# Optimization experiments

Hardware: AMD Instinct MI355X
Metric: run time of the kernel (lower is better)

The kernel has to match this reference:

```python
"""Hybrid decoder layer: macaron SwiGLU FFN -> parallel gated token mixers (LongNet-style dilated sliding-window attention with T5 relative bias  ||  S5 diagonal complex state-space layer + GLU) -> macaron SwiGLU FFN -> final RMSNorm.

Inputs:  x (BATCH, SEQ, D_MODEL) float32, plus per-layer weights stacked on a leading DEPTH axis
         and one T5 relative-bias table (N_BUCKETS, N_ATTN_HEADS) shared by all layers.
Output:  (BATCH, SEQ, D_MODEL).
All token mixing is causal: position t only reads positions <= t.
"""
import math
import jax, jax.numpy as jnp
from jax import lax

D_MODEL = 1024
BATCH = 4
SEQ = 8192
DEPTH = 1

HEAD_DIM = 64
HEADS_PER_GROUP = 4
DILATED_GROUPS = ((128, 1), (512, 4), (2048, 16))
N_ATTN_GROUPS = len(DILATED_GROUPS)
N_ATTN_HEADS = N_ATTN_GROUPS * HEADS_PER_GROUP
ATTN_WIDTH = N_ATTN_HEADS * HEAD_DIM
ATTN_OUT_WIDTH = HEADS_PER_GROUP * HEAD_DIM
BLOCK = 128
N_BUCKETS = 32
MAX_DISTANCE = 2048
NEG_INF = -1e30
SSM_GROUP = 16
SSM_WIDTH = 512
SSM_GROUPS = SSM_WIDTH // SSM_GROUP
SSM_STATE = 64
DT_MIN = 1e-3
DT_MAX = 1e-1
D_FF = 2816
EPS = 1e-6
IN_WIDTH = 3 * ATTN_WIDTH + SSM_WIDTH + 2 * D_MODEL


def rms_norm(x, g):
    xf = x.astype(jnp.float32)
    y = xf * lax.rsqrt(jnp.mean(xf * xf, axis=-1, keepdims=True) + EPS)
    return (y * g.astype(jnp.float32)).astype(x.dtype)


def swiglu(h, w_gate, w_up, w_down):
    return (jax.nn.silu(h @ w_gate) * (h @ w_up)) @ w_down


def t5_bucket(dist):
    """Causal T5 bucket of a non-negative token distance (int32 array)."""
    max_exact = N_BUCKETS // 2
    d = jnp.maximum(dist, 1).astype(jnp.float32)
    large = max_exact + (jnp.log(d / max_exact) / math.log(MAX_DISTANCE / max_exact)
                         * (N_BUCKETS - max_exact)).astype(jnp.int32)
    large = jnp.minimum(large, N_BUCKETS - 1)
    return jnp.where(dist < max_exact, dist, large)


def dilated_group_attention(q, k, v, bias_table_g, window, dilation):
    """q,k,v: (B, L, H, Dh), q pre-scaled. Query t attends to t, t-d, t-2d, ... t-window.
    Keys are gathered by stride: the sequence is split into `dilation` residue subsequences,
    on each of which the pattern is a causal band of window//dilation steps, evaluated on
    128-query blocks against (previous block, current block).
    Returns o (B, L, H, Dh) float32 and log softmax-denominator lse (B, L, H)."""
    B, L, H, Dh = q.shape
    M = L // dilation
    n_steps = window // dilation
    nb = -(-M // BLOCK)
    Mp = nb * BLOCK

    def to_sub(t):
        t = t.reshape(B, M, dilation, H, Dh).transpose(0, 2, 1, 3, 4).reshape(B * dilation, M, H, Dh)
        t = jnp.pad(t, ((0, 0), (0, Mp - M), (0, 0), (0, 0)))
        return t.reshape(B * dilation, nb, BLOCK, H, Dh)

    def with_prev(t):
        prev = jnp.pad(t, ((0, 0), (1, 0), (0, 0), (0, 0), (0, 0)))[:, :-1]
        return jnp.concatenate([prev, t], axis=2)

    qs = to_sub(q).astype(jnp.float32)
    kb = with_prev(to_sub(k)).astype(jnp.float32)
    vb = with_prev(to_sub(v)).astype(jnp.float32)

    qi = jnp.arange(BLOCK)[:, None]
    kj = jnp.arange(2 * BLOCK)[None, :]
    steps = qi + BLOCK - kj
    band = (steps >= 0) & (steps <= n_steps)
    first_ok = (jnp.arange(nb)[:, None] > 0) | (kj >= BLOCK)
    mask = band[None] & first_ok[:, None, :]
    bucket = t5_bucket(jnp.maximum(steps, 0) * dilation)
    bias = bias_table_g.astype(jnp.float32)[bucket].transpose(2, 0, 1)

    logits = jnp.einsum('bnqhd,bnkhd->bhnqk', qs, kb) + bias[None, :, None]
    logits = jnp.where(mask[None, None], logits, NEG_INF)
    m = jnp.max(logits, axis=-1, keepdims=True)
    p = jnp.exp(logits - m)
    denom = jnp.sum(p, axis=-1)
    o = jnp.einsum('bhnqk,bnkhd->bnqhd', p, vb) / denom.transpose(0, 2, 3, 1)[..., None]
    lse = m[..., 0] + jnp.log(denom)

    o = o.reshape(B * dilation, Mp, H, Dh)[:, :M]
    o = o.reshape(B, dilation, M, H, Dh).transpose(0, 2, 1, 3, 4).reshape(B, L, H, Dh)
    lse = lse.transpose(0, 2, 3, 1).reshape(B * dilation, Mp, H)[:, :M]
    lse = lse.reshape(B, dilation, M, H).transpose(0, 2, 1, 3).reshape(B, L, H)
    return o, lse


def s5_mixer(u, a_re, a_im, log_dt, b_re, b_im, c_re, c_im, d_skip):
    """u: (B, L, SSM_WIDTH). Each group of 16 channels drives one 64-dim complex diagonal
    state (MIMO), ZOH discretised with a per-group step; y = Re(C s) + D u."""
    B, L, _ = u.shape
    uf = u.astype(jnp.float32).reshape(B, L, SSM_GROUPS, SSM_GROUP)
    lam_re = a_re.astype(jnp.float32)
    lam_im = a_im.astype(jnp.float32)
    dt = jnp.exp(log_dt.astype(jnp.float32))[:, None]
    mag = jnp.exp(lam_re * dt)
    ab_re = mag * jnp.cos(lam_im * dt)
    ab_im = mag * jnp.sin(lam_im * dt)
    den = lam_re * lam_re + lam_im * lam_im
    xr = ab_re - 1.0
    coef_re = (xr * lam_re + ab_im * lam_im) / den
    coef_im = (ab_im * lam_re - xr * lam_im) / den
    br = b_re.astype(jnp.float32)
    bi = b_im.astype(jnp.float32)
    bb_re = coef_re[..., None] * br - coef_im[..., None] * bi
    bb_im = coef_re[..., None] * bi + coef_im[..., None] * br
    bu_re = jnp.einsum('gnc,blgc->lbgn', bb_re, uf)
    bu_im = jnp.einsum('gnc,blgc->lbgn', bb_im, uf)
    a_seq_re = jnp.broadcast_to(ab_re[None, None], (L, 1, SSM_GROUPS, SSM_STATE))
    a_seq_im = jnp.broadcast_to(ab_im[None, None], (L, 1, SSM_GROUPS, SSM_STATE))

    def combine(left, right):
        al_re, al_im, bl_re, bl_im = left
        ar_re, ar_im, brr, bri = right
        return (al_re * ar_re - al_im * ar_im,
                al_re * ar_im + al_im * ar_re,
                ar_re * bl_re - ar_im * bl_im + brr,
                ar_re * bl_im + ar_im * bl_re + bri)

    _, _, s_re, s_im = lax.associative_scan(combine, (a_seq_re, a_seq_im, bu_re, bu_im), axis=0)
    y = (jnp.einsum('gcn,lbgn->blgc', c_re.astype(jnp.float32), s_re)
         - jnp.einsum('gcn,lbgn->blgc', c_im.astype(jnp.float32), s_im)
         + d_skip.astype(jnp.float32).reshape(SSM_GROUPS, SSM_GROUP) * uf)
    return y.reshape(B, L, SSM_WIDTH).astype(u.dtype)


def setup_inputs(seed: int = 0) -> dict:
    key = jax.random.key(seed)
    ks = iter(jax.random.split(key, 32))
    f32 = jnp.float32

    def nrm(shape, scale):
        return jax.random.normal(next(ks), shape, f32) * scale

    def gain(shape):
        return 1.0 + 0.05 * jax.random.normal(next(ks), shape, f32)

    L_ = DEPTH
    n_idx = jnp.arange(SSM_STATE, dtype=f32)
    return {
        "x": jax.random.normal(next(ks), (BATCH, SEQ, D_MODEL), f32),
        "ffn1_norm": gain((L_, D_MODEL)),
        "ffn1_w_gate": nrm((L_, D_MODEL, D_FF), D_MODEL ** -0.5),
        "ffn1_w_up": nrm((L_, D_MODEL, D_FF), D_MODEL ** -0.5),
        "ffn1_w_down": nrm((L_, D_FF, D_MODEL), D_FF ** -0.5),
        "mix_norm": gain((L_, D_MODEL)),
        "w_in": nrm((L_, D_MODEL, IN_WIDTH), D_MODEL ** -0.5),
        "gate_bias": nrm((L_, 2 * D_MODEL), 0.1),
        "rel_bias_table": nrm((N_BUCKETS, N_ATTN_HEADS), 0.5),
        "ssm_a_re": -0.5 + nrm((L_, SSM_GROUPS, SSM_STATE), 0.01),
        "ssm_a_im": math.pi * n_idx + nrm((L_, SSM_GROUPS, SSM_STATE), 0.01),
        "ssm_log_dt": jax.random.uniform(next(ks), (L_, SSM_GROUPS), f32,
                                         math.log(DT_MIN), math.log(DT_MAX)),
        "ssm_b_re": nrm((L_, SSM_GROUPS, SSM_STATE, SSM_GROUP), (2 * SSM_GROUP) ** -0.5),
        "ssm_b_im": nrm((L_, SSM_GROUPS, SSM_STATE, SSM_GROUP), (2 * SSM_GROUP) ** -0.5),
        "ssm_c_re": nrm((L_, SSM_GROUPS, SSM_GROUP, SSM_STATE), (2 * SSM_STATE) ** -0.5),
        "ssm_c_im": nrm((L_, SSM_GROUPS, SSM_GROUP, SSM_STATE), (2 * SSM_STATE) ** -0.5),
        "ssm_d": nrm((L_, SSM_WIDTH), 1.0),
        "ssm_w_glu": nrm((L_, SSM_WIDTH, 2 * SSM_WIDTH), SSM_WIDTH ** -0.5),
        "w_attn_branch": nrm((L_, ATTN_OUT_WIDTH, D_MODEL), ATTN_OUT_WIDTH ** -0.5),
        "w_ssm_branch": nrm((L_, SSM_WIDTH, D_MODEL), SSM_WIDTH ** -0.5),
        "w_out": nrm((L_, D_MODEL, D_MODEL), D_MODEL ** -0.5),
        "ffn2_norm": gain((L_, D_MODEL)),
        "ffn2_w_gate": nrm((L_, D_MODEL, D_FF), D_MODEL ** -0.5),
        "ffn2_w_up": nrm((L_, D_MODEL, D_FF), D_MODEL ** -0.5),
        "ffn2_w_down": nrm((L_, D_FF, D_MODEL), D_FF ** -0.5),
        "final_norm": gain((D_MODEL,)),
    }


def reference(x, ffn1_norm, ffn1_w_gate, ffn1_w_up, ffn1_w_down, mix_norm, w_in, gate_bias,
              rel_bias_table, ssm_a_re, ssm_a_im, ssm_log_dt, ssm_b_re, ssm_b_im, ssm_c_re,
              ssm_c_im, ssm_d, ssm_w_glu, w_attn_branch, w_ssm_branch, w_out, ffn2_norm,
              ffn2_w_gate, ffn2_w_up, ffn2_w_down, final_norm):
    B, L, _ = x.shape
    scale = HEAD_DIM ** -0.5
    for l in range(DEPTH):
        x = x + 0.5 * swiglu(rms_norm(x, ffn1_norm[l]), ffn1_w_gate[l], ffn1_w_up[l], ffn1_w_down[l])

        h = rms_norm(x, mix_norm[l])
        z = h @ w_in[l]
        c0 = ATTN_WIDTH
        q = z[..., :c0].reshape(B, L, N_ATTN_HEADS, HEAD_DIM) * scale
        k = z[..., c0:2 * c0].reshape(B, L, N_ATTN_HEADS, HEAD_DIM)
        v = z[..., 2 * c0:3 * c0].reshape(B, L, N_ATTN_HEADS, HEAD_DIM)
        c1 = 3 * c0
        u = z[..., c1:c1 + SSM_WIDTH]
        c2 = c1 + SSM_WIDTH
        g_attn = jax.nn.sigmoid(z[..., c2:c2 + D_MODEL] + gate_bias[l, :D_MODEL])
        g_ssm = jax.nn.sigmoid(z[..., c2 + D_MODEL:] + gate_bias[l, D_MODEL:])

        outs, lses = [], []
        for g, (window, dilation) in enumerate(DILATED_GROUPS):
            hs = slice(g * HEADS_PER_GROUP, (g + 1) * HEADS_PER_GROUP)
            o_g, lse_g = dilated_group_attention(q[:, :, hs], k[:, :, hs], v[:, :, hs],
                                                 rel_bias_table[:, hs], window, dilation)
            outs.append(o_g)
            lses.append(lse_g)
        o_stack = jnp.stack(outs, axis=2)
        w_grp = jax.nn.softmax(jnp.stack(lses, axis=2), axis=2)
        o_attn = jnp.sum(w_grp[..., None] * o_stack, axis=2).reshape(B, L, ATTN_OUT_WIDTH)
        y_attn = o_attn.astype(x.dtype) @ w_attn_branch[l]

        y_s = jax.nn.gelu(s5_mixer(u, ssm_a_re[l], ssm_a_im[l], ssm_log_dt[l], ssm_b_re[l],
                                   ssm_b_im[l], ssm_c_re[l], ssm_c_im[l], ssm_d[l]))
        glu = y_s @ ssm_w_glu[l]
        y_s = glu[..., :SSM_WIDTH] * jax.nn.sigmoid(glu[..., SSM_WIDTH:])
        y_ssm = y_s @ w_ssm_branch[l]

        x = x + (g_attn * y_attn + g_ssm * y_ssm) @ w_out[l]

        x = x + 0.5 * swiglu(rms_norm(x, ffn2_norm[l]), ffn2_w_gate[l], ffn2_w_up[l], ffn2_w_down[l])
    return rms_norm(x, final_norm)
```

## Files before the change

kernel.hip:

```cpp
#include <hip/hip_runtime.h>
#include <hip/hip_cooperative_groups.h>
#include <cstdio>
#include <cstdint>
#include <cmath>
namespace cg = cooperative_groups;
#ifndef ONE_LAUNCH
#define ONE_LAUNCH 1
#endif
namespace pg8 {
#define PG8_LAS __attribute__((address_space(3)))
typedef unsigned short bf16_t;
typedef short bf16x8 __attribute__((ext_vector_type(8)));
typedef float f32x4 __attribute__((ext_vector_type(4)));
typedef unsigned u32x4 __attribute__((ext_vector_type(4)));
constexpr int BM = 256, BK = 64, HALF = 128, HTB = HALF * BK * 2  , STAGE_BYTES = 8 * HTB, NXCD = 8, WGM = 8;

__host__ __device__ __forceinline__ int lds_byte(int r, int c) { const int st = (r >> 4) * 2 + (c >> 5), rr = r & 15, cc = c & 31, ob = rr * 64 + cc * 2; return st * 1024 + (ob ^ (((ob >> 9) & 1) << 5)); }
__host__ __device__ __forceinline__ void stage_rc(int b, int& R, int& C) { const int st = b / 1024, sb = b % 1024, swz = sb ^ (((sb >> 9) & 1) << 5); R = (st >> 1) * 16 + swz / 64; C = (st & 1) * 32 + (swz % 64) / 2; }
__host__ __device__ __forceinline__ int perm32(int rho) { const int n = rho >> 4, i = rho & 15; return 8 * (i >> 2) + 4 * n + (i & 3); }

struct Unit { int pm, pn; };
struct Gemm { const bf16_t* A; const bf16_t* Bt; int M, N, K, lda, ldb, mtpg; size_t bgs; };

struct StaticOrder {
// ... 440 lines not shown
}

__device__ __forceinline__ float gelu_tanh(float x) {
    const float u = 0.7978845608028654f * (x + 0.044715f * x * x * x);
    const float e = __expf(2.f * u);
    const float th = 1.f - 2.f * __builtin_amdgcn_rcpf(e + 1.f);
    return 0.5f * x * (1.f + th);
}

__device__ __forceinline__ pg8::Gemm mk_gemm(const bf16_t* A, const bf16_t* Bt, int M, int N, int K) { return pg8::Gemm{A, Bt, M, N, K, K, K, 1 << 30, (size_t)0}; }

__global__ void __launch_bounds__(NTHREADS, 2) fwd_kernel(Params P) {
    extern __shared__ __attribute__((aligned(16))) unsigned char lds_raw[];
    LAS unsigned char* lds = (LAS unsigned char*)lds_raw;
    const int tid = threadIdx.x, lane = tid & 63, wave = __builtin_amdgcn_readfirstlane(tid >> 6);
    const int G = gridDim.x, bid = blockIdx.x;
    const int gw = bid * NWAVES + wave, NGW = G * NWAVES;
    unsigned char* ws = P.ws;
    float* ss1 = (float*)(ws + WS_SS1); float* ss2 = (float*)(ws + WS_SS2); float* ss3 = (float*)(ws + WS_SS3);
    float* bbar = (float*)(ws + WS_BBAR); float* lutg = (float*)(ws + WS_LUT); float* apow = (float*)(ws + WS_APOW);
    bf16_t* Wgu1 = (bf16_t*)(ws + WS_WGU1); bf16_t* Wd1 = (bf16_t*)(ws + WS_WD1); bf16_t* Win = (bf16_t*)(ws + WS_WIN); bf16_t* Wa = (bf16_t*)(ws + WS_WA);
    bf16_t* Wglu = (bf16_t*)(ws + WS_WGLU); bf16_t* Wsb = (bf16_t*)(ws + WS_WS); bf16_t* Wout = (bf16_t*)(ws + WS_WOUT); bf16_t* Wgu2 = (bf16_t*)(ws + WS_WGU2); bf16_t* Wd2 = (bf16_t*)(ws + WS_WD2);
    bf16_t* XB = (bf16_t*)(ws + WS_XB); bf16_t* Oc = (bf16_t*)(ws + WS_OC); bf16_t* Yg = (bf16_t*)(ws + WS_YG); float* Xs = (float*)(ws + WS_X);
    bf16_t* A1 = (bf16_t*)(ws + WS_A1); bf16_t* Qp = (bf16_t*)(ws + WS_Q); bf16_t* Kp = (bf16_t*)(ws + WS_K); bf16_t* Vtp = (bf16_t*)(ws + WS_VT);
    bf16_t* BtX = (bf16_t*)(ws + WS_BTX); bf16_t* BtY = (bf16_t*)(ws + WS_BTY); bf16_t* AY = (bf16_t*)(ws + WS_AY);
    bf16_t* M1 = (bf16_t*)(ws + WS_M1); bf16_t* Ys = (bf16_t*)(ws + WS_YS); bf16_t* MG = (bf16_t*)(ws + WS_MG);
    bf16_t* Gt = (bf16_t*)(ws + WS_G); bf16_t* Og = (bf16_t*)(ws + WS_OG); float* LSE = (float*)(ws + WS_LSE);
    const float* x = P.in[0];
    float* dumF = (float*)(ws + WS_G); bf16_t* dumB = (bf16_t*)(ws + WS_M1); float* ssd = (float*)(ws + WS_SSD);
    float* out = P.out;
    const int lo = P.ph_lo, hi = P.ph_hi;
    volatile LAS unsigned* misc = (volatile LAS unsigned*)(lds + 131072 + 64);
    if (tid < 2) misc[tid] = 0u;
    __syncthreads();
    XcdBarrier bar; bar.bar = (unsigned*)(ws + WS_BAR); bar.x = 0; bar.st = nullptr;
    if (hi - lo > 1) bar = xcd_barrier_post((unsigned*)(ws + WS_BAR), misc);
#ifndef REPEAT_PH
#define REPEAT_PH (-1)
#endif
#ifndef REPEAT_N
#define REPEAT_N 1
#endif
#define REPS(k) (((k) == REPEAT_PH) ? 1 + REPEAT_N : 1)
#ifndef PHMASK
#define PHMASK 0xFFFF
#endif
#define IN_PH(k) ((((PHMASK) >> (k)) & 1) && lo <= (k) && (k) < hi)
#define SEAM(k) do { if (IN_PH(k) && IN_PH((k) + 1)) { if ((k) == 0) cg::this_grid().sync(); else xcd_barrier(bar); } } while (0)

    if (IN_PH(0)) for (int rep = 0; rep < REPS(0); ++rep) {
        LAS float* scr = (LAS float*)(lds + wave * 16384);
        int itbase = 0;
#define DO_MAT(Wp, Kd, Nd, WTp, MODE, GAIN) do { const int nblk = (Nd) / 32, nit = ((Kd) / 64) * nblk; const int first = (gw - (itbase % NGW) + NGW) % NGW; \
            for (int it = first; it < nit; it += NGW) { const int kb = it / nblk, nb = it % nblk; transpose_item((Wp), (Kd), (Nd), (WTp), 64 * kb, 32 * nb, tdesc_row((MODE), (Nd), 32 * nb), (GAIN), scr, lane); } \
            itbase += nit; } while (0)
        DO_MAT(P.in[2], D, FF, Wgu1, 1, (const float*)nullptr); DO_MAT(P.in[3], D, FF, Wgu1, 2, (const float*)nullptr); DO_MAT(P.in[4], FF, D, Wd1, 0, (const float*)nullptr);
        DO_MAT(P.in[6], D, INW, Win, 0, P.in[5]); DO_MAT(P.in[18], 256, D, Wa, 0, (const float*)nullptr); DO_MAT(P.in[17], 512, D, Wglu, 3, (const float*)nullptr);
        DO_MAT(P.in[19], 512, D, Wsb, 0, (const float*)nullptr); DO_MAT(P.in[20], D, D, Wout, 0, (const float*)nullptr);
        DO_MAT(P.in[22], D, FF, Wgu2, 1, P.in[21]); DO_MAT(P.in[23], D, FF, Wgu2, 2, P.in[21]); DO_MAT(P.in[24], FF, D, Wd2, 0, (const float*)nullptr);
#undef DO_MAT
        { const float* g1 = P.in[1];
          for (int r = gw; r < T; r += NGW) {
            const f32x4* xr = (const f32x4*)(x + (size_t)r * D) + lane; f32x4 v[4]; float s = 0.f;
#pragma unroll
            for (int j = 0; j < 4; ++j) { v[j] = xr[64 * j]; s += (v[j][0] * v[j][0] + v[j][1] * v[j][1]) + (v[j][2] * v[j][2] + v[j][3] * v[j][3]); }
            const float rinv = 1.0f / sqrtf(wave_sum(s) * (1.0f / D) + EPS);
            u32x2* o8 = (u32x2*)(XB + (size_t)r * D) + lane;
#pragma unroll
            for (int j = 0; j < 4; ++j) { const f32x4 gg = ((const f32x4*)g1)[lane + 64 * j]; u32x2 w; w.x = pk2(v[j][0] * rinv * gg[0], v[j][1] * rinv * gg[1]); w.y = pk2(v[j][2] * rinv * gg[2], v[j][3] * rinv * gg[3]); o8[64 * j] = w; }
          } }
        for (int i = bid * NTHREADS + tid; i < 3 * T; i += G * NTHREADS) ((float*)(ws + WS_SS1))[i] = 0.f;
        for (int i = bid * NTHREADS + tid; i < 32 * 64; i += G * NTHREADS) {
            const int g = i >> 6;
            const float dt = expf(P.in[11][g]), lre = P.in[9][i], lim = P.in[10][i];
            const float zr = lre * dt, zi = lim * dt, em1 = expm1f(zr), mag = em1 + 1.0f, cz = cosf(zi), sz = sinf(zi), sh = sinf(0.5f * zi);
            const float abim = mag * sz;
            const float xr = em1 * cz - 2.0f * sh * sh;
            const float den = lre * lre + lim * lim;
            const float cre = (xr * lre + abim * lim) / den, cim = (abim * lre - xr * lim) / den;
            for (int p = 0; p <= 32; ++p) { const float mp = expf(zr * (float)p), ang = zi * (float)p; apow[(size_t)i * 66 + 2 * p] = mp * cosf(ang); apow[(size_t)i * 66 + 2 * p + 1] = mp * sinf(ang); }
            for (int c = 0; c < 16; ++c) { const float br = P.in[12][i * 16 + c], bi = P.in[13][i * 16 + c];
                bbar[i * 32 + c] = cre * br - cim * bi; bbar[i * 32 + 16 + c] = cre * bi + cim * br; }
        }
        for (int i = bid * NTHREADS + tid; i < 12 * 132; i += G * NTHREADS) { const int h = i / 132, s = i % 132; lutg[i] = (s <= 128) ? P.in[8][(int)P.bk[h >> 2][s] * 12 + h] : 0.f; }
    }
    SEAM(0);

    if (IN_PH(1)) for (int rep = 0; rep < REPS(1); ++rep) {
        const pg8::Gemm g = mk_gemm(XB, Wgu1, T, 2 * FF, D); pg8::StaticOrder S; S.init(T, 2 * FF, G, bid);
        pg8::EpiSwiglu E{A1, FF, nullptr};
        pg8::gemm_phase<pg8::EpiSwiglu, pg8::StaticOrder, true, true>(lds, g, S, E);
    }
    SEAM(1);
    if (IN_PH(2)) for (int rep = 0; rep < REPS(2); ++rep) {
        const pg8::Gemm g = mk_gemm(A1, Wd1, T, D, FF); pg8::StaticOrder S; S.init(T, D, G, bid);
        pg8::EpiResid E{x, rep ? dumF : out, XB, rep ? ssd : ss1, 0.5f};
        pg8::gemm_phase<pg8::EpiResid, pg8::StaticOrder, true, true>(lds, g, S, E);
    }
    SEAM(2);
    if (IN_PH(3)) for (int rep = 0; rep < REPS(3); ++rep) {
        const float* cre_g = P.in[14]; const float* cim_g = P.in[15]; const float* dsk = P.in[16];
        for (int i = bid * NTHREADS + tid; i < 32 * 64 * 32; i += G * NTHREADS) {
            const int ip = i & 31, gn = i >> 5, g = gn >> 6, n = gn & 63;
            const float wr_ = apow[(size_t)gn * 66 + 2 * (31 - ip)], wi_ = apow[(size_t)gn * 66 + 2 * (31 - ip) + 1];
            f32x4 br[4], bi[4];
#pragma unroll
            for (int q = 0; q < 4; ++q) { br[q] = *(const f32x4*)(bbar + gn * 32 + 4 * q); bi[q] = *(const f32x4*)(bbar + gn * 32 + 16 + 4 * q); }
            bf16_t* r0 = BtX + ((size_t)(g * 256 + 2 * n) * 512 + ip * 16);
            *(u32x4*)(r0) = pg8::pack8(br[0] * wr_ - bi[0] * wi_, br[1] * wr_ - bi[1] * wi_); *(u32x4*)(r0 + 8) = pg8::pack8(br[2] * wr_ - bi[2] * wi_, br[3] * wr_ - bi[3] * wi_);
            *(u32x4*)(r0 + 512) = pg8::pack8(bi[0] * wr_ + br[0] * wi_, bi[1] * wr_ + br[1] * wi_); *(u32x4*)(r0 + 512 + 8) = pg8::pack8(bi[2] * wr_ + br[2] * wi_, bi[3] * wr_ + br[3] * wi_);
        }
        for (int i = bid * NTHREADS + tid; i < 32 * 128 * 64; i += G * NTHREADS) { const int g = i >> 13, r = (i >> 6) & 127, c8 = i & 63; *(u32x4*)(BtX + ((size_t)(g * 256 + 128 + r) * 512 + c8 * 8)) = (u32x4){0u, 0u, 0u, 0u}; }
        for (int i = bid * NTHREADS + tid; i < 32 * 512 * 64; i += G * NTHREADS) {
            const int n = i & 63, row = (i >> 6) & 511, g = i >> 15, ii = row >> 4, co = row & 15;
            const float wr_ = apow[(size_t)(g * 64 + n) * 66 + 2 * (ii + 1)], wi_ = apow[(size_t)(g * 64 + n) * 66 + 2 * (ii + 1) + 1];
            const float cr = cre_g[(g * 16 + co) * 64 + n], ci = cim_g[(g * 16 + co) * 64 + n];
            *(unsigned*)(BtY + ((size_t)(g * 512 + row) * AYP + 512 + 2 * n)) = pg8::cvt_pk_bf16(cr * wr_ - ci * wi_, -(cr * wi_ + ci * wr_));
        }
        for (int it = gw; it < 32 * 63; it += NGW) {
            const int g = it / 63, tau = it - g * 63 - 31, ci = lane & 15, coq = lane >> 4;
            float kv[4] = {0.f, 0.f, 0.f, 0.f};
            if (tau >= 0) {
#pragma unroll 4
                for (int n = 0; n < 64; ++n) {
                    const int gn = g * 64 + n;
                    const float wr_ = apow[(size_t)gn * 66 + 2 * tau], wi_ = apow[(size_t)gn * 66 + 2 * tau + 1];
                    const float br = bbar[gn * 32 + ci], bi = bbar[gn * 32 + 16 + ci];
                    const float tr = wr_ * br - wi_ * bi, ti = wr_ * bi + wi_ * br;
#pragma unroll
                    for (int j = 0; j < 4; ++j) { const int co = coq + 4 * j; kv[j] += cre_g[(g * 16 + co) * 64 + n] * tr - cim_g[(g * 16 + co) * 64 + n] * ti; }
                }
                if (tau == 0) {
#pragma unroll
                    for (int j = 0; j < 4; ++j) if (coq + 4 * j == ci) kv[j] += dsk[16 * g + ci];
                }
            }
            const int at = tau < 0 ? -tau : tau;
#pragma unroll
            for (int j = 0; j < 4; ++j) {
                const bf16_t hv = (bf16_t)f2bf(kv[j]); const int co = coq + 4 * j;
                for (int q = 0; q < 32 - at; ++q) { const int ii = tau >= 0 ? q + tau : q, ip = tau >= 0 ? q : q + at; BtY[(size_t)(g * 512 + ii * 16 + co) * AYP + ip * 16 + ci] = hv; }
            }
        }
        const pg8::Gemm g = mk_gemm(XB, Win, T, INW, D); pg8::StaticOrder S; S.init(T, INW, G, bid);
        pg8::EpiZ E{Qp, Kp, Vtp, AY, Gt, ss1, P.in[7]};
        pg8::gemm_phase<pg8::EpiZ, pg8::StaticOrder, true, true>(lds, g, S, E);
    }
    SEAM(3);
    if (IN_PH(4)) for (int rep = 0; rep < REPS(4); ++rep) {
        { const pg8::Gemm g{AY, BtX, T, 256, 512, AYP, 512, 4, (size_t)256 * 512 * 2}; pg8::StaticOrder S; S.init(T, 256, G, bid);
          pg8::EpiX E{Xs};
          pg8::gemm_phase<pg8::EpiX, pg8::StaticOrder, true, true>(lds, g, S, E); }
        __syncthreads();
        LAS float* lut = (LAS float*)lds;
        for (int i = tid; i < 12 * 132; i += NTHREADS) lut[i] = lutg[i];
        __syncthreads();
        const int fr = lane & 15, fq = lane >> 4;
        for (int bu = bid; bu < NB * NH * 64; bu += G) {
            const int bh = bu >> 6, blk = bu & 63, b = bh / NH, h = bh - b * NH, g = h >> 2, sh = 2 * g, lm = 13 - sh, Msub = 1 << lm;
            const int tq0 = blk * 128 + 16 * wave, r = tq0 >> lm, m0 = tq0 & (Msub - 1);
            const bf16_t* Qb = Qp + (size_t)bh * L * 64; const bf16_t* Kb = Kp + (size_t)bh * L * 64; const bf16_t* Vb = Vtp + (size_t)bh * 64 * L;
            const LAS float* luth = lut + h * 132;
            bf16x8 qf[2];
#pragma unroll
            for (int ks = 0; ks < 2; ++ks) qf[ks] = *(const bf16x8*)(Qb + (size_t)(tq0 + fr) * 64 + 32 * ks + 8 * fq);
            float s[9][4];
#pragma unroll
            for (int kt = 1; kt <= 9; ++kt) {
                const int kb = m0 - 144 + 16 * kt;
                if (kb >= 0) {
                    const bf16_t* kp = Kb + (size_t)((r << lm) + kb + fr) * 64 + 8 * fq;
                    const bf16x8 k0 = *(const bf16x8*)kp, k1 = *(const bf16x8*)(kp + 32);
                    f32x4 a = (f32x4){0.f, 0.f, 0.f, 0.f};
                    a = __builtin_amdgcn_mfma_f32_16x16x32_bf16(k0, qf[0], a, 0, 0, 0);
                    a = __builtin_amdgcn_mfma_f32_16x16x32_bf16(k1, qf[1], a, 0, 0, 0);
#pragma unroll
                    for (int i = 0; i < 4; ++i) { const int st = (m0 + fr) - (kb + 4 * fq + i); const bool ok = (st >= 0) && (st <= 128);
                        const int sc = st < 0 ? 0 : (st > 128 ? 128 : st); s[kt - 1][i] = ok ? a[i] + luth[sc] : -1e30f; }
                } else {
#pragma unroll
                    for (int i = 0; i < 4; ++i) s[kt - 1][i] = -1e30f;
                }
            }
            float mx = -1e30f;
#pragma unroll
            for (int kt = 0; kt < 9; ++kt)
#pragma unroll
                for (int i = 0; i < 4; ++i) mx = fmaxf(mx, s[kt][i]);
            mx = fmaxf(mx, __shfl_xor(mx, 16)); mx = fmaxf(mx, __shfl_xor(mx, 32));
            float lsum = 0.f;
#pragma unroll
            for (int kt = 0; kt < 9; ++kt)
#pragma unroll
                for (int i = 0; i < 4; ++i) { s[kt][i] = __expf(s[kt][i] - mx); lsum += s[kt][i]; }
            lsum += __shfl_xor(lsum, 16); lsum += __shfl_xor(lsum, 32);
            f32x4 oacc[4];
#pragma unroll
            for (int dt = 0; dt < 4; ++dt) oacc[dt] = (f32x4){0.f, 0.f, 0.f, 0.f};
#pragma unroll
            for (int kp = 0; kp < 5; ++kp) {
                const int kb0 = m0 - 144 + 32 * kp, kb1 = kb0 + 16;
                u32x4 pw;
                if (kp == 0) { pw.x = 0u; pw.y = 0u; } else { pw.x = pg8::cvt_pk_bf16(s[2 * kp - 1][0], s[2 * kp - 1][1]); pw.y = pg8::cvt_pk_bf16(s[2 * kp - 1][2], s[2 * kp - 1][3]); }
                pw.z = pg8::cvt_pk_bf16(s[2 * kp][0], s[2 * kp][1]); pw.w = pg8::cvt_pk_bf16(s[2 * kp][2], s[2 * kp][3]);
                const bf16x8 pf = __builtin_bit_cast(bf16x8, pw);
                if (kb1 >= 0) {
#pragma unroll
                    for (int dt = 0; dt < 4; ++dt) {
                        const bf16_t* vp = Vb + (size_t)(16 * dt + fr) * L + (r << lm) + kb0 + 4 * fq;
                        u32x2 lo2 = (u32x2){0u, 0u};
                        if (kp > 0 && kb0 >= 0) lo2 = *(const u32x2*)vp;
                        const u32x2 hi2 = *(const u32x2*)(vp + 16);
                        const u32x4 vw = (u32x4){lo2.x, lo2.y, hi2.x, hi2.y};
                        oacc[dt] = __builtin_amdgcn_mfma_f32_16x16x32_bf16(__builtin_bit_cast(bf16x8, vw), pf, oacc[dt], 0, 0, 0);
                    }
                }
            }
            const float inv = 1.0f / lsum;
            const int tok = b * L + ((m0 + fr) << sh) + r;
            bf16_t* op = Og + ((size_t)g * T + tok) * 256 + (h & 3) * 64 + 4 * fq;
#pragma unroll
            for (int dt = 0; dt < 4; ++dt) { u32x2 w; w.x = pg8::cvt_pk_bf16(oacc[dt][0] * inv, oacc[dt][1] * inv); w.y = pg8::cvt_pk_bf16(oacc[dt][2] * inv, oacc[dt][3] * inv); *(u32x2*)(op + 16 * dt) = w; }
            if (fq == 0) LSE[((size_t)g * T + tok) * 4 + (h & 3)] = mx + __logf(lsum);
        }
        __syncthreads();
    }
    SEAM(4);
    if (IN_PH(5)) for (int rep = 0; rep < REPS(5); ++rep) {
        const int nsb = G < 128 ? G : 128;
        const bool scan_wave = (bid < 128 && wave == 0);
        if (scan_wave) {
          for (int item = bid; item < 128; item += G) {
            const int b = item >> 5, g = item & 31, gn = g * 64 + lane;
            const float a32r = apow[(size_t)gn * 66 + 64], a32i = apow[(size_t)gn * 66 + 65];
            float sre = 0.f, sim = 0.f;
            const size_t R0 = (size_t)(g * 1024 + b * 256);
#pragma unroll 16
            for (int k = 0; k < 256; ++k) {
                *(unsigned*)(AY + (R0 + k) * AYP + 512 + 2 * lane) = pg8::cvt_pk_bf16(sre, sim);
                const f32x2 xv = *(const f32x2*)(Xs + (R0 + k) * 128 + 2 * lane);
                const float nr = a32r * sre - a32i * sim + xv[0], ni = a32r * sim + a32i * sre + xv[1]; sre = nr; sim = ni;
            }
          }
        } else {
            const int NCW = NGW - nsb;
            const int cw = bid < nsb ? bid * 7 + wave - 1 : nsb * 7 + (bid - nsb) * 8 + wave;
            for (int it = cw; it < T / 2; it += NCW) {
                const int tok = it * 2 + (lane >> 5), ch = lane & 31, j = ch >> 3;
                const float l0 = LSE[((size_t)0 * T + tok) * 4 + j], l1 = LSE[((size_t)1 * T + tok) * 4 + j], l2 = LSE[((size_t)2 * T + tok) * 4 + j];
                const float mx = fmaxf(l0, fmaxf(l1, l2)); const float e0 = __expf(l0 - mx), e1 = __expf(l1 - mx), e2 = __expf(l2 - mx); const float inv = 1.0f / (e0 + e1 + e2);
                f32x4 a0, a1, b0, b1, c0, c1;
                pg8::unpack8(*(const u32x4*)(Og + ((size_t)0 * T + tok) * 256 + 8 * ch), a0, a1);
                pg8::unpack8(*(const u32x4*)(Og + ((size_t)1 * T + tok) * 256 + 8 * ch), b0, b1);
                pg8::unpack8(*(const u32x4*)(Og + ((size_t)2 * T + tok) * 256 + 8 * ch), c0, c1);
                const float w0 = e0 * inv, w1 = e1 * inv, w2 = e2 * inv;
                *(u32x4*)(Oc + (size_t)tok * 256 + 8 * ch) = pg8::pack8(a0 * w0 + b0 * w1 + c0 * w2, a1 * w0 + b1 * w1 + c1 * w2);
            }
        }
        __syncthreads();
    }
    SEAM(5);
    if (IN_PH(6)) for (int rep = 0; rep < REPS(6); ++rep) {
        { const pg8::Gemm g{AY, BtY, T, 512, AYP, AYP, AYP, 4, (size_t)512 * AYP * 2}; pg8::StaticOrder S; S.init(T, 512, G, bid);
          pg8::EpiY E{Yg};
          pg8::gemm_phase<pg8::EpiY, pg8::StaticOrder, true, true>(lds, g, S, E); }
        { const pg8::Gemm g = mk_gemm(Oc, Wa, T, D, 256); pg8::StaticOrder S; S.init(T, D, G, bid);
          pg8::EpiGateMul E{M1, Gt};
          pg8::gemm_phase<pg8::EpiGateMul, pg8::StaticOrder, true, true>(lds, g, S, E); }
    }
    SEAM(6);
    if (IN_PH(7)) for (int rep = 0; rep < REPS(7); ++rep) {
        const pg8::Gemm g = mk_gemm(Yg, Wglu, T, D, 512); pg8::StaticOrder S; S.init(T, D, G, bid);
        pg8::EpiGlu E{Ys};
        pg8::gemm_phase<pg8::EpiGlu, pg8::StaticOrder, true, true>(lds, g, S, E);
    }
    SEAM(7);
    if (IN_PH(8)) for (int rep = 0; rep < REPS(8); ++rep) {
        const pg8::Gemm g = mk_gemm(Ys, Wsb, T, D, 512); pg8::StaticOrder S; S.init(T, D, G, bid);
        pg8::EpiMerge E{MG, M1, Gt + 1024};
        pg8::gemm_phase<pg8::EpiMerge, pg8::StaticOrder, true, true>(lds, g, S, E);
    }
    SEAM(8);
    if (IN_PH(9)) for (int rep = 0; rep < REPS(9); ++rep) {
        const pg8::Gemm g = mk_gemm(MG, Wout, T, D, D); pg8::StaticOrder S; S.init(T, D, G, bid);
        pg8::EpiResid E{out, rep ? dumF : out, rep ? dumB : XB, rep ? ssd : ss2, 1.0f};
        pg8::gemm_phase<pg8::EpiResid, pg8::StaticOrder, true, true>(lds, g, S, E);
    }
    SEAM(9);
    if (IN_PH(10)) for (int rep = 0; rep < REPS(10); ++rep) {
        const pg8::Gemm g = mk_gemm(XB, Wgu2, T, 2 * FF, D); pg8::StaticOrder S; S.init(T, 2 * FF, G, bid);
        pg8::EpiSwiglu E{A1, FF, ss2};
        pg8::gemm_phase<pg8::EpiSwiglu, pg8::StaticOrder, true, true>(lds, g, S, E);
    }
    SEAM(10);
    if (IN_PH(11)) for (int rep = 0; rep < REPS(11); ++rep) {
        const pg8::Gemm g = mk_gemm(A1, Wd2, T, D, FF); pg8::StaticOrder S; S.init(T, D, G, bid);
        pg8::EpiResid E{out, rep ? dumF : out, nullptr, rep ? ssd : ss3, 0.5f};
        pg8::gemm_phase<pg8::EpiResid, pg8::StaticOrder, true, true>(lds, g, S, E);
    }
    SEAM(11);
    if (IN_PH(12)) for (int rep = 0; rep < REPS(12); ++rep) {
        const float* gf = P.in[25];
        for (int r = gw; r < T; r += NGW) {
            const float rinv = 1.0f / sqrtf(ss3[r] * (1.0f / D) + EPS);
            f32x4* xr = (f32x4*)(out + (size_t)r * D) + lane; f32x4* xw = (f32x4*)((rep ? dumF : out) + (size_t)r * D) + lane;
#pragma unroll
            for (int j = 0; j < 4; ++j) { const f32x4 gg = ((const f32x4*)gf)[lane + 64 * j]; xw[64 * j] = xr[64 * j] * rinv * gg; }
        }
    }
#undef IN_PH
#undef SEAM
}

extern "C" void kernel_launch(void* const* d_in, const int* in_sizes, int n_in, void* d_out, int out_size, void* d_ws, size_t ws_size, hipStream_t stream) {
    static int grid = 0;
    if (grid == 0) {
        if (n_in != 26 || ws_size < WS_END) { fprintf(stderr, "kernel_launch: expected 26 inputs and >= %zu bytes of workspace; got %d, %zu\n", (size_t)WS_END, n_in, ws_size); grid = -1; return; }
        int dev = 0, cus = 0, per_cu = 0;
        (void)hipGetDevice(&dev); (void)hipDeviceGetAttribute(&cus, hipDeviceAttributeMultiprocessorCount, dev);
        if (hipFuncSetAttribute((const void*)fwd_kernel, hipFuncAttributeMaxDynamicSharedMemorySize, LDS_BYTES) != hipSuccess) { fprintf(stderr, "kernel_launch: hipFuncSetAttribute failed\n"); grid = -1; return; }
        (void)hipOccupancyMaxActiveBlocksPerMultiprocessor(&per_cu, (const void*)fwd_kernel, NTHREADS, LDS_BYTES);
        if (per_cu < 1) { fprintf(stderr, "kernel_launch: occupancy query says %d blocks per CU\n", per_cu); per_cu = 1; }
        (void)hipGetLastError();
        grid = cus;
        fprintf(stderr, "kernel_launch: grid %d (CUs %d, occupancy %d per CU)\n", grid, cus, per_cu);
    }
    if (grid < 0) return;
    Params p{};
    for (int i = 0; i < 26; ++i) p.in[i] = (const float*)d_in[i];
    p.out = (float*)d_out; p.ws = (unsigned char*)d_ws;
    for (int g = 0; g < 3; ++g) { const int dil = g == 0 ? 1 : (g == 1 ? 4 : 16);
        for (int s = 0; s <= 128; ++s) { const int dist = s * dil; int bkt;
            if (dist < 16) bkt = dist; else { const float dd = (float)dist; int large = 16 + (int)(logf(dd / 16.0f) / (float)log(128.0) * 16.0f); if (large > 31) large = 31; bkt = large; }
            p.bk[g][s] = (unsigned char)bkt; } }
#if ONE_LAUNCH
    if (hipMemsetAsync((char*)d_ws + WS_BAR, 0, BAR_ZERO_BYTES, stream) != hipSuccess) { fprintf(stderr, "kernel_launch: memset failed\n"); return; }
    p.ph_lo = 0; p.ph_hi = N_PHASES;
    void* args[] = {&p};
    hipError_t e = hipLaunchCooperativeKernel((const void*)fwd_kernel, dim3(grid), dim3(NTHREADS), args, LDS_BYTES, stream);
    if (e != hipSuccess) fprintf(stderr, "cooperative launch failed: %s (grid %d)\n", hipGetErrorString(e), grid);
#else
    for (int ph = 0; ph < N_PHASES; ++ph) { p.ph_lo = ph; p.ph_hi = ph + 1; hipLaunchKernelGGL(fwd_kernel, dim3(grid), dim3(NTHREADS), LDS_BYTES, stream, p); }
#endif
}
```

Baseline: 2.190 ms.

## Stage attention K/V tiles in LDS with register prefetch and parallelize SSM chunk scan

The attention phase now loads each block's K and V band cooperatively into swizzled LDS. The next work unit's K/V/Q are prefetched into registers while the current one computes, replacing per-wave redundant global loads. The S5 inter-chunk scan is split across all 8 waves: each wave scans 32 steps locally, carries are combined via LDS using a^32 powers, then the outputs are written. This removes the single-wave 256-step serial loop, at the cost of block-wide barriers and the LSE combine now running after the scan rather than concurrently with it.

New measurement: 1.975 ms. -9.8%, faster.

```diff
diff --git a/kernel.hip b/kernel.hip
--- a/kernel.hip
+++ b/kernel.hip
@@ -616,110 +616,141 @@
           pg8::EpiX E{Xs};
           pg8::gemm_phase<pg8::EpiX, pg8::StaticOrder, true, true>(lds, g, S, E); }
         __syncthreads();
+        constexpr int AT_K = 6400, AT_V = AT_K + 32768;
         LAS float* lut = (LAS float*)lds;
         for (int i = tid; i < 12 * 132; i += NTHREADS) lut[i] = lutg[i];
-        __syncthreads();
         const int fr = lane & 15, fq = lane >> 4;
-        for (int bu = bid; bu < NB * NH * 64; bu += G) {
-            const int bh = bu >> 6, blk = bu & 63, b = bh / NH, h = bh - b * NH, g = h >> 2, sh = 2 * g, lm = 13 - sh, Msub = 1 << lm;
-            const int tq0 = blk * 128 + 16 * wave, r = tq0 >> lm, m0 = tq0 & (Msub - 1);
-            const bf16_t* Qb = Qp + (size_t)bh * L * 64; const bf16_t* Kb = Kp + (size_t)bh * L * 64; const bf16_t* Vb = Vtp + (size_t)bh * 64 * L;
-            const LAS float* luth = lut + h * 132;
-            bf16x8 qf[2];
-#pragma unroll
-            for (int ks = 0; ks < 2; ++ks) qf[ks] = *(const bf16x8*)(Qb + (size_t)(tq0 + fr) * 64 + 32 * ks + 8 * fq);
-            float s[9][4];
-#pragma unroll
-            for (int kt = 1; kt <= 9; ++kt) {
-                const int kb = m0 - 144 + 16 * kt;
-                if (kb >= 0) {
-                    const bf16_t* kp = Kb + (size_t)((r << lm) + kb + fr) * 64 + 8 * fq;
-                    const bf16x8 k0 = *(const bf16x8*)kp, k1 = *(const bf16x8*)(kp + 32);
-                    f32x4 a = (f32x4){0.f, 0.f, 0.f, 0.f};
-                    a = __builtin_amdgcn_mfma_f32_16x16x32_bf16(k0, qf[0], a, 0, 0, 0);
-                    a = __builtin_amdgcn_mfma_f32_16x16x32_bf16(k1, qf[1], a, 0, 0, 0);
-#pragma unroll
-                    for (int i = 0; i < 4; ++i) { const int st = (m0 + fr) - (kb + 4 * fq + i); const bool ok = (st >= 0) && (st <= 128);
-                        const int sc = st < 0 ? 0 : (st > 128 ? 128 : st); s[kt - 1][i] = ok ? a[i] + luth[sc] : -1e30f; }
-                } else {
-#pragma unroll
-                    for (int i = 0; i < 4; ++i) s[kt - 1][i] = -1e30f;
-                }
-            }
-            float mx = -1e30f;
-#pragma unroll
-            for (int kt = 0; kt < 9; ++kt)
-#pragma unroll
-                for (int i = 0; i < 4; ++i) mx = fmaxf(mx, s[kt][i]);
-            mx = fmaxf(mx, __shfl_xor(mx, 16)); mx = fmaxf(mx, __shfl_xor(mx, 32));
-            float lsum = 0.f;
-#pragma unroll
-            for (int kt = 0; kt < 9; ++kt)
-#pragma unroll
-                for (int i = 0; i < 4; ++i) { s[kt][i] = __expf(s[kt][i] - mx); lsum += s[kt][i]; }
-            lsum += __shfl_xor(lsum, 16); lsum += __shfl_xor(lsum, 32);
-            f32x4 oacc[4];
-#pragma unroll
-            for (int dt = 0; dt < 4; ++dt) oacc[dt] = (f32x4){0.f, 0.f, 0.f, 0.f};
-#pragma unroll
-            for (int kp = 0; kp < 5; ++kp) {
-                const int kb0 = m0 - 144 + 32 * kp, kb1 = kb0 + 16;
-                u32x4 pw;
-                if (kp == 0) { pw.x = 0u; pw.y = 0u; } else { pw.x = pg8::cvt_pk_bf16(s[2 * kp - 1][0], s[2 * kp - 1][1]); pw.y = pg8::cvt_pk_bf16(s[2 * kp - 1][2], s[2 * kp - 1][3]); }
-                pw.z = pg8::cvt_pk_bf16(s[2 * kp][0], s[2 * kp][1]); pw.w = pg8::cvt_pk_bf16(s[2 * kp][2], s[2 * kp][3]);
-                const bf16x8 pf = __builtin_bit_cast(bf16x8, pw);
-                if (kb1 >= 0) {
-#pragma unroll
-                    for (int dt = 0; dt < 4; ++dt) {
-                        const bf16_t* vp = Vb + (size_t)(16 * dt + fr) * L + (r << lm) + kb0 + 4 * fq;
-                        u32x2 lo2 = (u32x2){0u, 0u};
-                        if (kp > 0 && kb0 >= 0) lo2 = *(const u32x2*)vp;
-                        const u32x2 hi2 = *(const u32x2*)(vp + 16);
-                        const u32x4 vw = (u32x4){lo2.x, lo2.y, hi2.x, hi2.y};
-                        oacc[dt] = __builtin_amdgcn_mfma_f32_16x16x32_bf16(__builtin_bit_cast(bf16x8, vw), pf, oacc[dt], 0, 0, 0);
+        constexpr int NU = NB * NH * 64;
+        u32x4 kreg[4], vreg[4]; bf16x8 qreg[2];
+#define AT_DECODE(bu_) const int bh = (bu_) >> 6, blk = (bu_) & 63, b = bh / NH, h = bh - b * NH, g = h >> 2, sh = 2 * g, lm = 13 - sh; \
+        const int tq0 = blk * 128, r = tq0 >> lm, mb = tq0 & ((1 << lm) - 1), rbase = r << lm; \
+        const bf16_t* Qb = Qp + (size_t)bh * L * 64; const bf16_t* Kb = Kp + (size_t)bh * L * 64; const bf16_t* Vb = Vtp + (size_t)bh * 64 * L;
+#define AT_ISSUE(bu_) do { AT_DECODE(bu_) (void)b; (void)g; (void)sh; \
+            _Pragma("unroll") for (int j = 0; j < 4; ++j) { const int c = tid + 512 * j, key = c >> 3, part = c & 7; \
+                kreg[j] = (mb > 0 || key >= 128) ? *(const u32x4*)(Kb + (size_t)(rbase + mb - 128 + key) * 64 + part * 8) : (u32x4){0u, 0u, 0u, 0u}; } \
+            _Pragma("unroll") for (int j = 0; j < 4; ++j) { const int c = tid + 512 * j, d = c >> 5, part = c & 31; \
+                vreg[j] = (mb > 0 || part >= 16) ? *(const u32x4*)(Vb + (size_t)d * L + rbase + mb - 128 + part * 8) : (u32x4){0u, 0u, 0u, 0u}; } \
+            _Pragma("unroll") for (int ks = 0; ks < 2; ++ks) qreg[ks] = *(const bf16x8*)(Qb + (size_t)(tq0 + 16 * wave + fr) * 64 + 32 * ks + 8 * fq); } while (0)
+        int bu = bid;
+        if (bu < NU) AT_ISSUE(bu);
+        while (bu < NU) {
+#pragma unroll
+            for (int j = 0; j < 4; ++j) { const int c = tid + 512 * j, key = c >> 3, part = c & 7; *(LAS u32x4*)(lds + AT_K + key * 128 + ((part ^ (key & 7)) << 4)) = kreg[j]; }
+#pragma unroll
+            for (int j = 0; j < 4; ++j) { const int c = tid + 512 * j, d = c >> 5, part = c & 31; *(LAS u32x4*)(lds + AT_V + d * 512 + ((part ^ (d & 15)) << 4)) = vreg[j]; }
+            const bf16x8 qf0 = qreg[0], qf1 = qreg[1];
+            __syncthreads();
+            const int nbu = bu + G;
+            if (nbu < NU) AT_ISSUE(nbu);
+            {
+                AT_DECODE(bu) (void)Qb; (void)Kb; (void)Vb; (void)rbase;
+                const int m0 = mb + 16 * wave;
+                const LAS float* luth = lut + h * 132;
+                float s[9][4];
+#pragma unroll
+                for (int kt = 1; kt <= 9; ++kt) {
+                    const int kb = m0 - 144 + 16 * kt, krel = 16 * wave - 16 + 16 * kt;
+                    if (kb >= 0) {
+                        const int row = krel + fr;
+                        const bf16x8 k0 = *(const LAS bf16x8*)(lds + AT_K + row * 128 + ((fq ^ (row & 7)) << 4));
+                        const bf16x8 k1 = *(const LAS bf16x8*)(lds + AT_K + row * 128 + (((fq + 4) ^ (row & 7)) << 4));
+                        f32x4 a = (f32x4){0.f, 0.f, 0.f, 0.f};
+                        a = __builtin_amdgcn_mfma_f32_16x16x32_bf16(k0, qf0, a, 0, 0, 0);
+                        a = __builtin_amdgcn_mfma_f32_16x16x32_bf16(k1, qf1, a, 0, 0, 0);
+#pragma unroll
+                        for (int i = 0; i < 4; ++i) { const int st = (m0 + fr) - (kb + 4 * fq + i); const bool ok = (st >= 0) && (st <= 128);
+                            const int sc = st < 0 ? 0 : (st > 128 ? 128 : st); s[kt - 1][i] = ok ? a[i] + luth[sc] : -1e30f; }
+                    } else {
+#pragma unroll
+                        for (int i = 0; i < 4; ++i) s[kt - 1][i] = -1e30f;
                     }
                 }
-            }
-            const float inv = 1.0f / lsum;
-            const int tok = b * L + ((m0 + fr) << sh) + r;
-            bf16_t* op = Og + ((size_t)g * T + tok) * 256 + (h & 3) * 64 + 4 * fq;
-#pragma unroll
-            for (int dt = 0; dt < 4; ++dt) { u32x2 w; w.x = pg8::cvt_pk_bf16(oacc[dt][0] * inv, oacc[dt][1] * inv); w.y = pg8::cvt_pk_bf16(oacc[dt][2] * inv, oacc[dt][3] * inv); *(u32x2*)(op + 16 * dt) = w; }
-            if (fq == 0) LSE[((size_t)g * T + tok) * 4 + (h & 3)] = mx + __logf(lsum);
-        }
+                float mx = -1e30f;
+#pragma unroll
+                for (int kt = 0; kt < 9; ++kt)
+#pragma unroll
+                    for (int i = 0; i < 4; ++i) mx = fmaxf(mx, s[kt][i]);
+                mx = fmaxf(mx, __shfl_xor(mx, 16)); mx = fmaxf(mx, __shfl_xor(mx, 32));
+                float lsum = 0.f;
+#pragma unroll
+                for (int kt = 0; kt < 9; ++kt)
+#pragma unroll
+                    for (int i = 0; i < 4; ++i) { s[kt][i] = __expf(s[kt][i] - mx); lsum += s[kt][i]; }
+                lsum += __shfl_xor(lsum, 16); lsum += __shfl_xor(lsum, 32);
+                f32x4 oacc[4];
+#pragma unroll
+                for (int dt = 0; dt < 4; ++dt) oacc[dt] = (f32x4){0.f, 0.f, 0.f, 0.f};
+#pragma unroll
+                for (int kp = 0; kp < 5; ++kp) {
+                    const int kb0 = m0 - 144 + 32 * kp, kb1 = kb0 + 16, krel0 = 16 * wave - 16 + 32 * kp;
+                    u32x4 pw;
+                    if (kp == 0) { pw.x = 0u; pw.y = 0u; } else { pw.x = pg8::cvt_pk_bf16(s[2 * kp - 1][0], s[2 * kp - 1][1]); pw.y = pg8::cvt_pk_bf16(s[2 * kp - 1][2], s[2 * kp - 1][3]); }
+                    pw.z = pg8::cvt_pk_bf16(s[2 * kp][0], s[2 * kp][1]); pw.w = pg8::cvt_pk_bf16(s[2 * kp][2], s[2 * kp][3]);
+                    const bf16x8 pf = __builtin_bit_cast(bf16x8, pw);
+                    if (kb1 >= 0) {
+                        const int u0 = (krel0 >> 2) + fq;
+#pragma unroll
+                        for (int dt = 0; dt < 4; ++dt) {
+                            const int row = 16 * dt + fr;
+                            u32x2 lo2 = (u32x2){0u, 0u};
+                            if (kp > 0 && kb0 >= 0) lo2 = *(const LAS u32x2*)(lds + AT_V + row * 512 + (((u0 >> 1) ^ (row & 15)) << 4) + ((u0 & 1) << 3));
+                            const u32x2 hi2 = *(const LAS u32x2*)(lds + AT_V + row * 512 + ((((u0 + 4) >> 1) ^ (row & 15)) << 4) + ((u0 & 1) << 3));
+                            const u32x4 vw = (u32x4){lo2.x, lo2.y, hi2.x, hi2.y};
+                            oacc[dt] = __builtin_amdgcn_mfma_f32_16x16x32_bf16(__builtin_bit_cast(bf16x8, vw), pf, oacc[dt], 0, 0, 0);
+                        }
+                    }
+                }
+                const float inv = 1.0f / lsum;
+                const int tok = b * L + ((m0 + fr) << sh) + r;
+                bf16_t* op = Og + ((size_t)g * T + tok) * 256 + (h & 3) * 64 + 4 * fq;
+#pragma unroll
+                for (int dt = 0; dt < 4; ++dt) { u32x2 w; w.x = pg8::cvt_pk_bf16(oacc[dt][0] * inv, oacc[dt][1] * inv); w.y = pg8::cvt_pk_bf16(oacc[dt][2] * inv, oacc[dt][3] * inv); *(u32x2*)(op + 16 * dt) = w; }
+                if (fq == 0) LSE[((size_t)g * T + tok) * 4 + (h & 3)] = mx + __logf(lsum);
+            }
+            __syncthreads();
+            bu = nbu;
+        }
+#undef AT_DECODE
+#undef AT_ISSUE
         __syncthreads();
     }
     SEAM(4);
     if (IN_PH(5)) for (int rep = 0; rep < REPS(5); ++rep) {
-        const int nsb = G < 128 ? G : 128;
-        const bool scan_wave = (bid < 128 && wave == 0);
-        if (scan_wave) {
-          for (int item = bid; item < 128; item += G) {
+        for (int item = bid; item < 128; item += G) {
+            LAS float* ex = (LAS float*)lds;
             const int b = item >> 5, g = item & 31, gn = g * 64 + lane;
             const float a32r = apow[(size_t)gn * 66 + 64], a32i = apow[(size_t)gn * 66 + 65];
+            const size_t R0 = (size_t)(g * 1024 + b * 256 + 32 * wave);
+            f32x2 xv[32];
+#pragma unroll
+            for (int k = 0; k < 32; ++k) xv[k] = *(const f32x2*)(Xs + (R0 + k) * 128 + 2 * lane);
             float sre = 0.f, sim = 0.f;
-            const size_t R0 = (size_t)(g * 1024 + b * 256);
-#pragma unroll 16
-            for (int k = 0; k < 256; ++k) {
+#pragma unroll
+            for (int k = 0; k < 32; ++k) { const float nr = a32r * sre - a32i * sim + xv[k][0], ni = a32r * sim + a32i * sre + xv[k][1]; sre = nr; sim = ni; }
+            __syncthreads();
+            ex[(wave * 64 + lane) * 2] = sre; ex[(wave * 64 + lane) * 2 + 1] = sim;
+            float pr = a32r, pi = a32i;
+#pragma unroll
+            for (int q = 0; q < 5; ++q) { const float nr = pr * pr - pi * pi, ni = 2.f * pr * pi; pr = nr; pi = ni; }
+            __syncthreads();
+            sre = 0.f; sim = 0.f;
+            for (int v = 0; v < wave; ++v) { const float er = ex[(v * 64 + lane) * 2], ei = ex[(v * 64 + lane) * 2 + 1]; const float nr = pr * sre - pi * sim + er, ni = pr * sim + pi * sre + ei; sre = nr; sim = ni; }
+#pragma unroll
+            for (int k = 0; k < 32; ++k) {
                 *(unsigned*)(AY + (R0 + k) * AYP + 512 + 2 * lane) = pg8::cvt_pk_bf16(sre, sim);
-                const f32x2 xv = *(const f32x2*)(Xs + (R0 + k) * 128 + 2 * lane);
-                const float nr = a32r * sre - a32i * sim + xv[0], ni = a32r * sim + a32i * sre + xv[1]; sre = nr; sim = ni;
-            }
-          }
-        } else {
-            const int NCW = NGW - nsb;
-            const int cw = bid < nsb ? bid * 7 + wave - 1 : nsb * 7 + (bid - nsb) * 8 + wave;
-            for (int it = cw; it < T / 2; it += NCW) {
-                const int tok = it * 2 + (lane >> 5), ch = lane & 31, j = ch >> 3;
-                const float l0 = LSE[((size_t)0 * T + tok) * 4 + j], l1 = LSE[((size_t)1 * T + tok) * 4 + j], l2 = LSE[((size_t)2 * T + tok) * 4 + j];
-                const float mx = fmaxf(l0, fmaxf(l1, l2)); const float e0 = __expf(l0 - mx), e1 = __expf(l1 - mx), e2 = __expf(l2 - mx); const float inv = 1.0f / (e0 + e1 + e2);
-                f32x4 a0, a1, b0, b1, c0, c1;
-                pg8::unpack8(*(const u32x4*)(Og + ((size_t)0 * T + tok) * 256 + 8 * ch), a0, a1);
-                pg8::unpack8(*(const u32x4*)(Og + ((size_t)1 * T + tok) * 256 + 8 * ch), b0, b1);
-                pg8::unpack8(*(const u32x4*)(Og + ((size_t)2 * T + tok) * 256 + 8 * ch), c0, c1);
-                const float w0 = e0 * inv, w1 = e1 * inv, w2 = e2 * inv;
-                *(u32x4*)(Oc + (size_t)tok * 256 + 8 * ch) = pg8::pack8(a0 * w0 + b0 * w1 + c0 * w2, a1 * w0 + b1 * w1 + c1 * w2);
-            }
+                const float nr = a32r * sre - a32i * sim + xv[k][0], ni = a32r * sim + a32i * sre + xv[k][1]; sre = nr; sim = ni;
+            }
+        }
+        for (int it = gw; it < T / 2; it += NGW) {
+            const int tok = it * 2 + (lane >> 5), ch = lane & 31, j = ch >> 3;
+            const float l0 = LSE[((size_t)0 * T + tok) * 4 + j], l1 = LSE[((size_t)1 * T + tok) * 4 + j], l2 = LSE[((size_t)2 * T + tok) * 4 + j];
+            const float mx = fmaxf(l0, fmaxf(l1, l2)); const float e0 = __expf(l0 - mx), e1 = __expf(l1 - mx), e2 = __expf(l2 - mx); const float inv = 1.0f / (e0 + e1 + e2);
+            f32x4 a0, a1, b0, b1, c0, c1;
+            pg8::unpack8(*(const u32x4*)(Og + ((size_t)0 * T + tok) * 256 + 8 * ch), a0, a1);
+            pg8::unpack8(*(const u32x4*)(Og + ((size_t)1 * T + tok) * 256 + 8 * ch), b0, b1);
+            pg8::unpack8(*(const u32x4*)(Og + ((size_t)2 * T + tok) * 256 + 8 * ch), c0, c1);
+            const float w0 = e0 * inv, w1 = e1 * inv, w2 = e2 * inv;
+            *(u32x4*)(Oc + (size_t)tok * 256 + 8 * ch) = pg8::pack8(a0 * w0 + b0 * w1 + c0 * w2, a1 * w0 + b1 * w1 + c1 * w2);
         }
         __syncthreads();
     }
```
